# Optimization experiments

Measured on AMD Instinct MI355X. Metric: run time of the kernel, lower is better.

## Reference

```python
"""Streaming hybrid encoder trunk (YOCO-style dual path), DEPTH layers.

Layers 0..N_A-1 : chunked gMLP spatial-gating token mixer + squared-ReLU MLP.
Layers N_A..DEPTH-1 : chunked band attention (own chunk + 8 previous chunks of
    64 frames) with learned clipped relative-position bias, all attending to ONE
    shared K/V computed from the residual stream after the last gMLP layer.
Every sub-layer uses sandwich RMSNorm: x + post_norm(f(pre_norm(x))).
All mixing is chunk-causal with CHUNK = 64.

Inputs: x (BATCH, SEQ, D_MODEL) float32 plus parameters. Output: (BATCH, SEQ, D_MODEL).
"""
import jax, jax.numpy as jnp
from jax import lax

D_MODEL = 1024
BATCH = 4
SEQ = 4096
DEPTH = 4

CHUNK = 64
N_A_LAYERS = DEPTH // 2
N_B_LAYERS = DEPTH - N_A_LAYERS
GMLP_BLOCK = 128
GMLP_WIDTH = D_MODEL
GMLP_GROUPS = 8
GMLP_GROUP_DIM = GMLP_WIDTH // GMLP_GROUPS
ATTN_HEADS = 16
HEAD_DIM = D_MODEL // ATTN_HEADS
LEFT_CHUNKS = 8
BAND_CHUNKS = LEFT_CHUNKS + 1
BAND = BAND_CHUNKS * CHUNK
REL_CLIP = 256
FFN_HIDDEN = 4 * D_MODEL
RMS_EPS = 1e-6
LN_EPS = 1e-5
NEG_INF = -1e30


def rms_norm(x, g):
    xf = x.astype(jnp.float32)
    y = xf * lax.rsqrt(jnp.mean(xf * xf, axis=-1, keepdims=True) + RMS_EPS)
    return (y * g.astype(jnp.float32)).astype(x.dtype)


def layer_norm(x, g, b):
    xf = x.astype(jnp.float32)
    mu = jnp.mean(xf, axis=-1, keepdims=True)
    xc = xf - mu
    var = jnp.mean(xc * xc, axis=-1, keepdims=True)
    y = xc * lax.rsqrt(var + LN_EPS) * g.astype(jnp.float32) + b.astype(jnp.float32)
    return y.astype(x.dtype)


def gmlp_spatial_gating(h, w_in, ln_g, ln_b, w_s, b_s, w_out):
    """u * (W_s v + b) per 128-frame block and per channel group.
    h: (B,S,D); w_in: (D,2W); w_s: (G,128,128); b_s: (G,128); w_out: (W,D)."""
    bsz, seq, _ = h.shape
    nblk = seq // GMLP_BLOCK
    uv = jax.nn.gelu(h @ w_in)
    u, v = jnp.split(uv, 2, axis=-1)
    v = layer_norm(v, ln_g, ln_b)
    v = v.reshape(bsz, nblk, GMLP_BLOCK, GMLP_GROUPS, GMLP_GROUP_DIM)
    chunk_id = jnp.arange(GMLP_BLOCK) // CHUNK
    mask = chunk_id[:, None] >= chunk_id[None, :]
    w_masked = jnp.where(mask[None], w_s, jnp.zeros((), w_s.dtype))
    sv = jnp.einsum('gij,bnjgd->bnigd', w_masked, v)
    sv = sv + jnp.transpose(b_s)[None, None, :, :, None]
    gate = sv.reshape(bsz, seq, GMLP_WIDTH)
    return (u * gate) @ w_out


def shared_kv_band(h, kv_norm_g, w_k, w_v):
    """Shared K/V from the stream, gathered into per-chunk 9-chunk key bands.
    Returns k_band, v_band: (B,NC,BAND,H,Dh); valid: (NC,BAND) bool."""
    bsz, seq, _ = h.shape
    nc = seq // CHUNK
    hn = rms_norm(h, kv_norm_g)
    k = (hn @ w_k).reshape(bsz, nc, CHUNK, ATTN_HEADS, HEAD_DIM)
    v = (hn @ w_v).reshape(bsz, nc, CHUNK, ATTN_HEADS, HEAD_DIM)

    def band(t):
        tp = jnp.pad(t, ((0, 0), (LEFT_CHUNKS, 0), (0, 0), (0, 0), (0, 0)))
        tb = jnp.stack([tp[:, o:o + nc] for o in range(BAND_CHUNKS)], axis=2)
        return tb.reshape(bsz, nc, BAND, ATTN_HEADS, HEAD_DIM)

    key_chunk = jnp.arange(nc)[:, None] + jnp.arange(BAND_CHUNKS)[None, :] - LEFT_CHUNKS
    valid = jnp.repeat(key_chunk >= 0, CHUNK, axis=1)
    return band(k), band(v), valid


def relative_bias(table):
    """table: (H, 2*REL_CLIP+1) -> bias (H, CHUNK, BAND); distance = query pos - key pos."""
    q_pos = jnp.arange(CHUNK)[:, None] + LEFT_CHUNKS * CHUNK
    k_pos = jnp.arange(BAND)[None, :]
    idx = jnp.clip(q_pos - k_pos, -REL_CLIP, REL_CLIP) + REL_CLIP
    return table[:, idx]


def chunk_band_attention(h, w_q, rel_table, w_o, k_band, v_band, valid):
    """Each 64-frame query chunk attends to its own chunk and the 8 previous chunks."""
    bsz, seq, _ = h.shape
    nc = seq // CHUNK
    q = (h @ w_q).reshape(bsz, nc, CHUNK, ATTN_HEADS, HEAD_DIM)
    s = jnp.einsum('bcqhd,bckhd->bchqk', q, k_band).astype(jnp.float32)
    s = s * (HEAD_DIM ** -0.5) + relative_bias(rel_table).astype(jnp.float32)[None, None]
    s = jnp.where(valid[None, :, None, None, :], s, NEG_INF)
    p = jax.nn.softmax(s, axis=-1).astype(h.dtype)
    o = jnp.einsum('bchqk,bckhd->bcqhd', p, v_band).reshape(bsz, seq, D_MODEL)
    return o @ w_o


def sq_relu_mlp(h, w_up, w_down):
    return jnp.square(jax.nn.relu(h @ w_up)) @ w_down


def setup_inputs(seed: int = 0) -> dict:
    key = jax.random.key(seed)
    ks = jax.random.split(key, 16)
    nrm = jax.random.normal
    D, W, G, H = D_MODEL, GMLP_WIDTH, GMLP_GROUPS, ATTN_HEADS
    return {
        "x": nrm(ks[0], (BATCH, SEQ, D), jnp.float32),
        "norm_g": 1.0 + 0.1 * nrm(ks[1], (DEPTH, 4, D), jnp.float32),
        "a_w_in": nrm(ks[2], (N_A_LAYERS, D, 2 * W), jnp.float32) * D ** -0.5,
        "a_ln_g": 1.0 + 0.1 * nrm(ks[3], (N_A_LAYERS, W), jnp.float32),
        "a_ln_b": 0.02 * nrm(ks[4], (N_A_LAYERS, W), jnp.float32),
        "a_w_s": nrm(ks[5], (N_A_LAYERS, G, GMLP_BLOCK, GMLP_BLOCK), jnp.float32) * GMLP_BLOCK ** -0.5,
        "a_b_s": 1.0 + 0.1 * nrm(ks[6], (N_A_LAYERS, G, GMLP_BLOCK), jnp.float32),
        "a_w_out": nrm(ks[7], (N_A_LAYERS, W, D), jnp.float32) * W ** -0.5,
        "kv_norm_g": 1.0 + 0.1 * nrm(ks[8], (D,), jnp.float32),
        "w_k": nrm(ks[9], (D, D), jnp.float32) * D ** -0.5,
        "w_v": nrm(ks[10], (D, D), jnp.float32) * D ** -0.5,
        "b_w_q": nrm(ks[11], (N_B_LAYERS, D, D), jnp.float32) * D ** -0.5,
        "b_rel_bias": 0.5 * nrm(ks[12], (N_B_LAYERS, H, 2 * REL_CLIP + 1), jnp.float32),
        "b_w_o": nrm(ks[13], (N_B_LAYERS, D, D), jnp.float32) * D ** -0.5,
        "w_up": nrm(ks[14], (DEPTH, D, FFN_HIDDEN), jnp.float32) * D ** -0.5,
        "w_down": nrm(ks[15], (DEPTH, FFN_HIDDEN, D), jnp.float32) * FFN_HIDDEN ** -0.5,
    }


def reference(x, norm_g, a_w_in, a_ln_g, a_ln_b, a_w_s, a_b_s, a_w_out,
              kv_norm_g, w_k, w_v, b_w_q, b_rel_bias, b_w_o, w_up, w_down):
    h = x
    k_band = v_band = valid = None
    for layer in range(DEPTH):
        g = norm_g[layer]
        if layer < N_A_LAYERS:
            m = gmlp_spatial_gating(rms_norm(h, g[0]), a_w_in[layer], a_ln_g[layer],
                                    a_ln_b[layer], a_w_s[layer], a_b_s[layer], a_w_out[layer])
        else:
            if layer == N_A_LAYERS:
                k_band, v_band, valid = shared_kv_band(h, kv_norm_g, w_k, w_v)
            j = layer - N_A_LAYERS
            m = chunk_band_attention(rms_norm(h, g[0]), b_w_q[j], b_rel_bias[j], b_w_o[j],
                                     k_band, v_band, valid)
        h = h + rms_norm(m, g[1])
        f = sq_relu_mlp(rms_norm(h, g[2]), w_up[layer], w_down[layer])
        h = h + rms_norm(f, g[3])
    return h
```

## Files before the change

### kernel.hip

```cpp
#include <hip/hip_runtime.h>
#include <hip/hip_cooperative_groups.h>
#include <cstdio>
#include <cstdint>
namespace cg = cooperative_groups;
__device__ __forceinline__ int opaque_lane() { int l = __builtin_amdgcn_mbcnt_hi(~0u, __builtin_amdgcn_mbcnt_lo(~0u, 0u)); asm volatile("" : "+v"(l)); return l; }
template <class T> __device__ __forceinline__ T* opaque_ptr(T* p) { asm volatile("" : "+s"(p)); return p; }
namespace pg8 {
#define PG8_LAS __attribute__((address_space(3)))
typedef unsigned short bf16_t;
typedef short bf16x8 __attribute__((ext_vector_type(8)));
typedef float f32x4 __attribute__((ext_vector_type(4)));
typedef unsigned u32x4 __attribute__((ext_vector_type(4)));
constexpr int BM = 256, BK = 64, HALF = 128, HTB = HALF * BK * 2  , STAGE_BYTES = 8 * HTB, NXCD = 8, WGM = 8;

__host__ __device__ __forceinline__ int lds_byte(int r, int c) { const int st = (r >> 4) * 2 + (c >> 5), rr = r & 15, cc = c & 31, ob = rr * 64 + cc * 2; return st * 1024 + (ob ^ (((ob >> 9) & 1) << 5)); }
__host__ __device__ __forceinline__ void stage_rc(int b, int& R, int& C) { const int st = b / 1024, sb = b % 1024, swz = sb ^ (((sb >> 9) & 1) << 5); R = (st >> 1) * 16 + swz / 64; C = (st & 1) * 32 + (swz % 64) / 2; }
__host__ __device__ __forceinline__ int perm32(int rho) { const int n = rho >> 4, i = rho & 15; return 8 * (i >> 2) + 4 * n + (i & 3); }

struct Unit { int pm, pn; };
struct Gemm { const bf16_t* A; const bf16_t* Bt; int M, N, K; };

struct StaticOrder {
    int nM, nN, nwg, G, c;
    __host__ __device__ void init(int M, int N, int G_, int c_) { nM = M / BM; nN = N / BM; nwg = nM * nN; G = G_; c = c_; }
    __host__ __device__ bool next(int i, Unit& u) const {
        const long L = (long)i * G + c; if (L >= nwg) return false;
        int wgid = (int)L; { const int q = nwg / NXCD, r = nwg % NXCD, xcd = wgid % NXCD, off = wgid / NXCD; wgid = (xcd < r ? xcd * (q + 1) : r * (q + 1) + (xcd - r) * q) + off; }
        const int nig = WGM * nN, gid = wgid / nig, fm = gid * WGM, gsz = (nM - fm) < WGM ? (nM - fm) : WGM;
        u.pm = fm + ((wgid % nig) % gsz); u.pn = (wgid % nig) / gsz; return true;
    }
    __device__ __forceinline__ void a_ready(const Unit&) const {}
    __device__ __forceinline__ void done(const Unit&) const {}
};

__device__ __forceinline__ unsigned cvt_pk_bf16(float lo, float hi) { unsigned r; asm volatile("v_cvt_pk_bf16_f32 %0, %1, %2" : "=v"(r) : "v"(lo), "v"(hi)); return r; }
typedef float f32x2 __attribute__((ext_vector_type(2)));
typedef unsigned u32x2 __attribute__((ext_vector_type(2)));
__device__ __forceinline__ float gelu_tanh_f(float x) {
    const float u = x * (0.7978845608f + 0.0356774081f * x * x);
    const float e = __builtin_amdgcn_exp2f(-2.885390082f * u);
    return x * __builtin_amdgcn_rcpf(1.0f + e);
}
template <int ACT> __device__ __forceinline__ f32x4 act4(f32x4 v) {
    if (ACT == 1) { v[0] = gelu_tanh_f(v[0]); v[1] = gelu_tanh_f(v[1]); v[2] = gelu_tanh_f(v[2]); v[3] = gelu_tanh_f(v[3]); }
    if (ACT == 2) { v[0] = fmaxf(v[0], 0.f); v[1] = fmaxf(v[1], 0.f); v[2] = fmaxf(v[2], 0.f); v[3] = fmaxf(v[3], 0.f); v = v * v; }
    return v;
}
template <int ACT> struct EpiRow {
    static constexpr bool PERM = true, AFTER_DRAIN = false;
    bf16_t* O; bf16_t* O2; int ldc; int split_pn; const float* rs; float scale0;
    __device__ __forceinline__ void operator()(const f32x4 (&acc)[2][2][4][2], const Unit& u, int wr, int wc, int fr, int fq) const {
        const int row0 = u.pm * BM + wr * 64 + fr;
        bf16_t* base = O; int colt = u.pn * BM; float sc = scale0;
        if (u.pn >= split_pn) { base = O2; colt -= split_pn * BM; sc = 1.f; }
        const int col0 = colt + wc * 32 + 8 * fq;
#pragma unroll
        for (int ai = 0; ai < 2; ++ai)
#pragma unroll
            for (int m = 0; m < 4; ++m) {
                const int row = row0 + ai * HALF + m * 16;
                const float r = rs[row] * sc;
                bf16_t* rowp = base + (size_t)row * ldc + col0;
#pragma unroll
                for (int bj = 0; bj < 2; ++bj) {
                    const f32x4 v0 = act4<ACT>(acc[ai][bj][m][0] * r), v1 = act4<ACT>(acc[ai][bj][m][1] * r);
                    u32x4 w; w.x = cvt_pk_bf16(v0[0], v0[1]); w.y = cvt_pk_bf16(v0[2], v0[3]); w.z = cvt_pk_bf16(v1[0], v1[1]); w.w = cvt_pk_bf16(v1[2], v1[3]);
                    *(u32x4*)(rowp + bj * HALF) = w;
                }
            }
    }
};
template <int MODE> struct EpiCol {
    static constexpr bool PERM = true, AFTER_DRAIN = false;
    bf16_t* O; int ldc; const float* cs; float* psum; float* psq;
    __device__ __forceinline__ void operator()(const f32x4 (&acc)[2][2][4][2], const Unit& u, int wr, int wc, int fr, int fq) const {
        const int row0 = u.pm * BM + wr * 64 + fr, col0 = u.pn * BM + wc * 32 + 8 * fq;
        f32x4 sv[2][2], s1[2][2], s2[2][2];
#pragma unroll
        for (int bj = 0; bj < 2; ++bj)
#pragma unroll
            for (int n = 0; n < 2; ++n) { sv[bj][n] = *(const f32x4*)(cs + col0 + bj * HALF + 4 * n); s1[bj][n] = (f32x4){0.f, 0.f, 0.f, 0.f}; s2[bj][n] = (f32x4){0.f, 0.f, 0.f, 0.f}; }
#pragma unroll
        for (int ai = 0; ai < 2; ++ai)
#pragma unroll
            for (int m = 0; m < 4; ++m) {
                bf16_t* rowp = O + (size_t)(row0 + ai * HALF + m * 16) * ldc;
#pragma unroll
                for (int bj = 0; bj < 2; ++bj) {
                    if (MODE == 0) {
                        const f32x4 v0 = act4<1>(acc[ai][bj][m][0] * sv[bj][0]), v1 = act4<1>(acc[ai][bj][m][1] * sv[bj][1]);
                        s1[bj][0] += v0; s2[bj][0] += v0 * v0; s1[bj][1] += v1; s2[bj][1] += v1 * v1;
                        u32x4 w; w.x = cvt_pk_bf16(v0[0], v0[1]); w.y = cvt_pk_bf16(v0[2], v0[3]); w.z = cvt_pk_bf16(v1[0], v1[1]); w.w = cvt_pk_bf16(v1[2], v1[3]);
                        *(u32x4*)(rowp + col0 + bj * HALF) = w;
                    } else {
                        const f32x4 v0 = acc[ai][bj][m][0] * sv[bj][0], v1 = acc[ai][bj][m][1] * sv[bj][1];
                        const int gb = u.pn * BM + bj * HALF + wc * 32 + 16 * (fq >> 1) + 4 * (fq & 1);
                        u32x2 a, b; a.x = cvt_pk_bf16(v0[0], v0[1]); a.y = cvt_pk_bf16(v0[2], v0[3]); b.x = cvt_pk_bf16(v1[0], v1[1]); b.y = cvt_pk_bf16(v1[2], v1[3]);
                        *(u32x2*)(rowp + gb) = a; *(u32x2*)(rowp + gb + 8) = b;
                    }
                }
            }
        if (MODE == 0) {
#pragma unroll
            for (int bj = 0; bj < 2; ++bj)
#pragma unroll
                for (int n = 0; n < 2; ++n) {
#pragma unroll
                    for (int e = 0; e < 4; ++e) {
                        float a = s1[bj][n][e], b = s2[bj][n][e];
                        a += __shfl_xor(a, 1); b += __shfl_xor(b, 1); a += __shfl_xor(a, 2); b += __shfl_xor(b, 2);
                        a += __shfl_xor(a, 4); b += __shfl_xor(b, 4); a += __shfl_xor(a, 8); b += __shfl_xor(b, 8);
                        s1[bj][n][e] = a; s2[bj][n][e] = b;
                    }
                    if (fr == 0) {
                        const size_t po = (size_t)(u.pm * 2 + wr) * ldc + col0 + bj * HALF + 4 * n;
                        *(f32x4*)(psum + po) = s1[bj][n]; *(f32x4*)(psq + po) = s2[bj][n];
                    }
                }
        }
    }
};
struct EpiSq {
    static constexpr bool PERM = true, AFTER_DRAIN = false;
    bf16_t* O; int ldc; float* psq;
    __device__ __forceinline__ void operator()(const f32x4 (&acc)[2][2][4][2], const Unit& u, int wr, int wc, int fr, int fq) const {
        const int row0 = u.pm * BM + wr * 64 + fr, col0 = u.pn * BM + wc * 32 + 8 * fq;
#pragma unroll
        for (int ai = 0; ai < 2; ++ai)
#pragma unroll
            for (int m = 0; m < 4; ++m) {
                const int row = row0 + ai * HALF + m * 16;
                bf16_t* rowp = O + (size_t)row * ldc + col0;
                float s = 0.f;
#pragma unroll
                for (int bj = 0; bj < 2; ++bj) {
                    const f32x4 v0 = acc[ai][bj][m][0], v1 = acc[ai][bj][m][1];
                    s += (v0[0] * v0[0] + v0[1] * v0[1]) + (v0[2] * v0[2] + v0[3] * v0[3]) + (v1[0] * v1[0] + v1[1] * v1[1]) + (v1[2] * v1[2] + v1[3] * v1[3]);
                    u32x4 w; w.x = cvt_pk_bf16(v0[0], v0[1]); w.y = cvt_pk_bf16(v0[2], v0[3]); w.z = cvt_pk_bf16(v1[0], v1[1]); w.w = cvt_pk_bf16(v1[2], v1[3]);
                    *(u32x4*)(rowp + bj * HALF) = w;
                }
                s += __shfl_xor(s, 16); s += __shfl_xor(s, 32);
                if (fq == 0) psq[(size_t)row * 16 + u.pn * 4 + wc] = s;
            }
    }
};
template <class Epi, class Sched, bool ALIGN_EPI = false, bool SP2 = false>
__device__ __forceinline__ void gemm_phase(PG8_LAS unsigned char* lds, const Gemm g, const Sched& S, const Epi& E, const int wid) {
    const int lane = opaque_lane(), tid = wid * 64 + lane, wr = wid >> 2, wc = wid & 3, fr = lane & 15, fq = lane >> 4;
    const int K = g.K, nt = K / BK;
    unsigned voffA[2], voffB[2];
#pragma unroll
    for (int i = 0; i < 2; ++i) { int R, C; stage_rc(tid * 16 + i * 8192, R, C); const int Rb = Epi::PERM ? ((R & ~31) + perm32(R & 31)) : R;
        voffA[i] = (unsigned)(R * K + C) * 2u; voffB[i] = (unsigned)(Rb * K + C) * 2u; }
    const size_t kstep = (size_t)(BK * 2);
    const size_t hstep = (size_t)HALF * K * 2;
    const size_t tstep = 2 * hstep;
    const unsigned ldsw = (unsigned)wid * 1024u;
    const int aoff = lds_byte(wr * 64 + fr, fq * 8), boff = lds_byte(wc * 32 + fr, fq * 8);
#define PG8_SA(b, h) (((b) * 2 + (h)) * HTB)
#define PG8_SB(b, h) ((4 + (b) * 2 + (h)) * HTB)
#define PG8_STAGE(bufoff, gbase, voff) do { _Pragma("unroll") for (int _i = 0; _i < 2; ++_i) \
        __builtin_amdgcn_global_load_lds((const unsigned*)((const char*)(gbase) + (voff)[_i]), (PG8_LAS unsigned*)(lds + (bufoff) + ldsw + _i * 8192), 16, 0, 0); } while (0)
#define PG8_LDA(dst, b, h) do { _Pragma("unroll") for (int m = 0; m < 4; ++m) _Pragma("unroll") for (int k = 0; k < 2; ++k) dst[m][k] = *(const PG8_LAS bf16x8*)(lds + PG8_SA(b, h) + aoff + m * 2048 + k * 1024); } while (0)
#define PG8_LDB(dst, b, h) do { _Pragma("unroll") for (int n = 0; n < 2; ++n) _Pragma("unroll") for (int k = 0; k < 2; ++k) dst[n][k] = *(const PG8_LAS bf16x8*)(lds + PG8_SB(b, h) + boff + n * 2048 + k * 1024); } while (0)
#define PG8_MMA(ai, bj, At, Bt) do { __builtin_amdgcn_s_setprio(1); _Pragma("unroll") for (int m = 0; m < 4; ++m) _Pragma("unroll") for (int n = 0; n < 2; ++n) _Pragma("unroll") for (int k = 0; k < 2; ++k) \
        acc[ai][bj][m][n] = __builtin_amdgcn_mfma_f32_16x16x32_bf16(Bt[n][k], At[m][k], acc[ai][bj][m][n], 0, 0, 0); __builtin_amdgcn_s_setprio(0); } while (0)
#define PG8_WAIT_V(n) asm volatile("s_waitcnt vmcnt(" #n ")" ::: "memory")
#define PG8_WAIT_L(n) asm volatile("s_waitcnt lgkmcnt(" #n ")" ::: "memory")
#define PG8_BAR __builtin_amdgcn_s_barrier()
#define PG8_SCHED __builtin_amdgcn_sched_barrier(0)
    Unit cur, nxt; int ui = 0;
    if (!S.next(0, cur)) return;
    f32x4 acc[2][2][4][2];
#pragma unroll
    for (int a = 0; a < 2; ++a)
#pragma unroll
        for (int b = 0; b < 2; ++b)
#pragma unroll
            for (int m = 0; m < 4; ++m)
#pragma unroll
                for (int n = 0; n < 2; ++n) acc[a][b][m][n] = (f32x4){0.f, 0.f, 0.f, 0.f};
    bf16x8 At[4][2], B0[2][2], B1[2][2];
    const char* cA = (const char*)g.A + (size_t)cur.pm * tstep; const char* cB = (const char*)g.Bt + (size_t)cur.pn * tstep;
    S.a_ready(cur);
    if constexpr (SP2) {
        PG8_STAGE(PG8_SB(0, 0), cB, voffB); PG8_STAGE(PG8_SB(0, 1), cB + hstep, voffB); PG8_STAGE(PG8_SA(0, 0), cA, voffA); PG8_STAGE(PG8_SA(0, 1), cA + hstep, voffA);
        if (wr == 1) PG8_BAR;
        PG8_WAIT_V(2); PG8_BAR;
        PG8_STAGE(PG8_SB(1, 0), cB + kstep, voffB); PG8_STAGE(PG8_SA(1, 0), cA + kstep, voffA); PG8_STAGE(PG8_SB(1, 1), cB + hstep + kstep, voffB);
        PG8_WAIT_V(6); PG8_BAR;
    } else {
        PG8_STAGE(PG8_SB(0, 0), cB, voffB); PG8_STAGE(PG8_SA(0, 0), cA, voffA); PG8_STAGE(PG8_SB(0, 1), cB + hstep, voffB); PG8_STAGE(PG8_SA(0, 1), cA + hstep, voffA);
        if (wr == 1) PG8_BAR;
        PG8_WAIT_V(4); PG8_BAR;
        PG8_STAGE(PG8_SB(1, 0), cB + kstep, voffB); PG8_STAGE(PG8_SA(1, 0), cA + kstep, voffA); PG8_STAGE(PG8_SB(1, 1), cB + hstep + kstep, voffB);
        PG8_WAIT_V(6); PG8_BAR;
    }
    for (;;) {
        const bool has_next = S.next(ui + 1, nxt);
        const char* nA = has_next ? (const char*)g.A + (size_t)nxt.pm * tstep : cA; const char* nB = has_next ? (const char*)g.Bt + (size_t)nxt.pn * tstep : cB;
        for (int t = 0; t < nt; t += 2) {
            const bool last = (t == nt - 2);
            const char* a1 = cA + (size_t)(t + 1) * kstep;
            const char* a2 = last ? nA : cA + (size_t)(t + 2) * kstep; const char* b2 = last ? nB : cB + (size_t)(t + 2) * kstep;
            const char* a3 = a2 + kstep; const char* b3 = b2 + kstep;
            if (last && has_next) S.a_ready(nxt);
            if constexpr (SP2) {
            PG8_LDB(B0, 0, 0); PG8_LDB(B1, 0, 1); PG8_SCHED; PG8_LDA(At, 0, 0); PG8_STAGE(PG8_SA(1, 1), a1 + hstep, voffA);
            PG8_WAIT_V(8); PG8_WAIT_L(0); PG8_BAR; PG8_MMA(0, 0, At, B0); PG8_MMA(0, 1, At, B1); PG8_BAR; PG8_SCHED;
            PG8_LDA(At, 0, 1); PG8_STAGE(PG8_SB(0, 0), b2, voffB); PG8_STAGE(PG8_SB(0, 1), b2 + hstep, voffB); PG8_STAGE(PG8_SA(0, 0), a2, voffA);
            PG8_WAIT_V(8); PG8_WAIT_L(0); PG8_BAR; PG8_MMA(1, 0, At, B0); PG8_MMA(1, 1, At, B1); PG8_BAR; PG8_SCHED;
            PG8_LDB(B0, 1, 0); PG8_LDB(B1, 1, 1); PG8_SCHED; PG8_LDA(At, 1, 0); PG8_STAGE(PG8_SA(0, 1), a2 + hstep, voffA);
            PG8_WAIT_V(8); PG8_WAIT_L(0); PG8_BAR; PG8_MMA(0, 0, At, B0); PG8_MMA(0, 1, At, B1); PG8_BAR; PG8_SCHED;
            PG8_LDA(At, 1, 1); PG8_STAGE(PG8_SB(1, 0), b3, voffB); PG8_STAGE(PG8_SB(1, 1), b3 + hstep, voffB); PG8_STAGE(PG8_SA(1, 0), a3, voffA);
            PG8_WAIT_V(8); PG8_WAIT_L(0); PG8_BAR; PG8_MMA(1, 0, At, B0); PG8_MMA(1, 1, At, B1); PG8_BAR; PG8_SCHED;
            } else {
            PG8_LDB(B0, 0, 0); PG8_SCHED; PG8_LDA(At, 0, 0); PG8_STAGE(PG8_SA(1, 1), a1 + hstep, voffA);
            PG8_WAIT_L(8); PG8_BAR; PG8_WAIT_L(0); PG8_MMA(0, 0, At, B0); PG8_BAR; PG8_SCHED;
            PG8_LDB(B1, 0, 1); PG8_STAGE(PG8_SB(0, 0), b2, voffB);
            PG8_BAR; PG8_WAIT_L(0); PG8_MMA(0, 1, At, B1); PG8_BAR;
            PG8_LDA(At, 0, 1); PG8_STAGE(PG8_SA(0, 0), a2, voffA);
            PG8_BAR; PG8_WAIT_L(0); PG8_MMA(1, 0, At, B0); PG8_BAR; PG8_SCHED;
            PG8_STAGE(PG8_SB(0, 1), b2 + hstep, voffB);
            PG8_WAIT_V(6); PG8_BAR; PG8_MMA(1, 1, At, B1); PG8_BAR;
            PG8_LDB(B0, 1, 0); PG8_SCHED; PG8_LDA(At, 1, 0); PG8_STAGE(PG8_SA(0, 1), a2 + hstep, voffA);
            PG8_WAIT_L(8); PG8_BAR; PG8_WAIT_L(0); PG8_MMA(0, 0, At, B0); PG8_BAR; PG8_SCHED;
            PG8_LDB(B1, 1, 1); PG8_STAGE(PG8_SB(1, 0), b3, voffB);
            PG8_BAR; PG8_WAIT_L(0); PG8_MMA(0, 1, At, B1); PG8_BAR;
            PG8_LDA(At, 1, 1); PG8_STAGE(PG8_SA(1, 0), a3, voffA);
            PG8_BAR; PG8_WAIT_L(0); PG8_MMA(1, 0, At, B0); PG8_BAR; PG8_SCHED;
            PG8_STAGE(PG8_SB(1, 1), b3 + hstep, voffB);
            PG8_WAIT_V(6); PG8_BAR; PG8_MMA(1, 1, At, B1); PG8_BAR;
            }
        }
        if constexpr (ALIGN_EPI) { if (wr == 0) PG8_BAR; }
        if constexpr (!Epi::AFTER_DRAIN) { E(acc, cur, wr, wc, fr, fq); S.done(cur); }
        if (!has_next) break;
#pragma unroll
        for (int a = 0; a < 2; ++a)
#pragma unroll
            for (int b = 0; b < 2; ++b)
#pragma unroll
                for (int m = 0; m < 4; ++m)
#pragma unroll
                    for (int n = 0; n < 2; ++n) acc[a][b][m][n] = (f32x4){0.f, 0.f, 0.f, 0.f};
        cur = nxt; cA = nA; cB = nB; ++ui;
        if constexpr (ALIGN_EPI) { if (wr == 1) PG8_BAR; }
    }
    PG8_WAIT_V(0);
    if constexpr (!ALIGN_EPI) { if (wr == 0) PG8_BAR; }
    PG8_BAR;
// ... 69 lines not shown
    float* out; unsigned char* ws;
};

__device__ __forceinline__ void convert_layer(const Params& P, int layer, LAS float* scr, int gw, int NGW, int lane) {
    unsigned char* ws = opaque_ptr(P.ws);
    const float* g = P.norm_g + (size_t)layer * 4 * D;
    const int q1 = NGW / 4;
    if (layer < 2) {
        convert_job(P.a_w_in + (size_t)layer * D * 2048, g, D, 2048, (bf16_t*)(ws + WS_WA), 0, scr, gw, NGW, lane);
        convert_job(P.a_w_out + (size_t)layer * D * D, nullptr, D, D, (bf16_t*)(ws + WS_WB), 2 * q1, scr, gw, NGW, lane);
    } else {
        const int j = layer - 2;
        convert_job(P.b_w_q + (size_t)j * D * D, g, D, D, (bf16_t*)(ws + WS_WA), 0, scr, gw, NGW, lane);
        if (layer == 2) {
            convert_job(P.w_k, P.kv_norm_g, D, D, (bf16_t*)(ws + WS_WA) + (size_t)D * D, q1, scr, gw, NGW, lane);
            convert_job(P.w_v, P.kv_norm_g, D, D, (bf16_t*)(ws + WS_WA) + (size_t)2 * D * D, 2 * q1, scr, gw, NGW, lane);
        }
        convert_job(P.b_w_o + (size_t)j * D * D, nullptr, D, D, (bf16_t*)(ws + WS_WB), 3 * q1, scr, gw, NGW, lane);
    }
    convert_job(P.w_up + (size_t)layer * D * FF, g + 2 * D, D, FF, (bf16_t*)(ws + WS_WUP), 0, scr, gw, NGW, lane);
    convert_job(P.w_down + (size_t)layer * FF * D, nullptr, FF, D, (bf16_t*)(ws + WS_WDN), 0, scr, gw, NGW, lane);
}

__device__ __forceinline__ void rowpass0(int gw, int NGW, int lane, const float* x, bf16_t* hb, float* rstd) {
    for (int row0 = gw * 4; row0 < M; row0 += NGW * 4) {
        f32x4 hv[4][4]; float sq[4];
#pragma unroll
        for (int rr = 0; rr < 4; ++rr)
#pragma unroll
            for (int j = 0; j < 4; ++j) hv[rr][j] = *(const f32x4*)(x + (size_t)(row0 + rr) * D + 4 * lane + 256 * j);
#pragma unroll
        for (int rr = 0; rr < 4; ++rr) { float s = 0.f;
#pragma unroll
            for (int j = 0; j < 4; ++j) s += (hv[rr][j][0] * hv[rr][j][0] + hv[rr][j][1] * hv[rr][j][1]) + (hv[rr][j][2] * hv[rr][j][2] + hv[rr][j][3] * hv[rr][j][3]);
            sq[rr] = s; }
#pragma unroll
        for (int o = 1; o < 64; o <<= 1) { sq[0] += __shfl_xor(sq[0], o); sq[1] += __shfl_xor(sq[1], o); sq[2] += __shfl_xor(sq[2], o); sq[3] += __shfl_xor(sq[3], o); }
        if (lane < 4) { const float sv = lane == 0 ? sq[0] : lane == 1 ? sq[1] : lane == 2 ? sq[2] : sq[3]; rstd[row0 + lane] = 1.0f / sqrtf(sv * (1.0f / D) + 1e-6f); }
#pragma unroll
        for (int rr = 0; rr < 4; ++rr)
#pragma unroll
            for (int j = 0; j < 4; ++j) { u32x2 w; w.x = pk2(hv[rr][j][0], hv[rr][j][1]); w.y = pk2(hv[rr][j][2], hv[rr][j][3]); *(u32x2*)(hb + (size_t)(row0 + rr) * D + 4 * lane + 256 * j) = w; }
    }
}
__device__ __forceinline__ void rowpass(int gw, int NGW, int lane, bf16_t* hb, const bf16_t* mb, const float* psq, const float* g, float* rstd, float* fout) {
    f32x4 gv[4];
#pragma unroll
    for (int j = 0; j < 4; ++j) gv[j] = *(const f32x4*)(g + 4 * lane + 256 * j);
    for (int row0 = gw * 4; row0 < M; row0 += NGW * 4) {
        float mq = psq[(size_t)row0 * 16 + lane];
        u32x2 mr[4][4], hr[4][4];
#pragma unroll
        for (int rr = 0; rr < 4; ++rr)
#pragma unroll
            for (int j = 0; j < 4; ++j) { const size_t o = (size_t)(row0 + rr) * D + 4 * lane + 256 * j; mr[rr][j] = *(const u32x2*)(mb + o); hr[rr][j] = *(const u32x2*)(hb + o); }
        mq += __shfl_xor(mq, 1); mq += __shfl_xor(mq, 2); mq += __shfl_xor(mq, 4); mq += __shfl_xor(mq, 8);
        float sq[4]; f32x4 hv[4][4];
#pragma unroll
        for (int rr = 0; rr < 4; ++rr) {
            const float rm = 1.0f / sqrtf(__shfl(mq, 16 * rr) * (1.0f / D) + 1e-6f);
            float s = 0.f;
#pragma unroll
            for (int j = 0; j < 4; ++j) {
                f32x4 mv, h0; mv[0] = bflo(mr[rr][j].x); mv[1] = bfhi(mr[rr][j].x); mv[2] = bflo(mr[rr][j].y); mv[3] = bfhi(mr[rr][j].y);
                h0[0] = bflo(hr[rr][j].x); h0[1] = bfhi(hr[rr][j].x); h0[2] = bflo(hr[rr][j].y); h0[3] = bfhi(hr[rr][j].y);
                hv[rr][j] = h0 + mv * rm * gv[j];
                s += (hv[rr][j][0] * hv[rr][j][0] + hv[rr][j][1] * hv[rr][j][1]) + (hv[rr][j][2] * hv[rr][j][2] + hv[rr][j][3] * hv[rr][j][3]);
            }
            sq[rr] = s;
        }
        if (fout) {
#pragma unroll
            for (int rr = 0; rr < 4; ++rr)
#pragma unroll
                for (int j = 0; j < 4; ++j) *(f32x4*)(fout + (size_t)(row0 + rr) * D + 4 * lane + 256 * j) = hv[rr][j];
        } else {
#pragma unroll
            for (int o = 1; o < 64; o <<= 1) { sq[0] += __shfl_xor(sq[0], o); sq[1] += __shfl_xor(sq[1], o); sq[2] += __shfl_xor(sq[2], o); sq[3] += __shfl_xor(sq[3], o); }
            if (lane < 4) { const float sv = lane == 0 ? sq[0] : lane == 1 ? sq[1] : lane == 2 ? sq[2] : sq[3]; rstd[row0 + lane] = 1.0f / sqrtf(sv * (1.0f / D) + 1e-6f); }
#pragma unroll
            for (int rr = 0; rr < 4; ++rr)
#pragma unroll
                for (int j = 0; j < 4; ++j) { u32x2 w; w.x = pk2(hv[rr][j][0], hv[rr][j][1]); w.y = pk2(hv[rr][j][2], hv[rr][j][3]); *(u32x2*)(hb + (size_t)(row0 + rr) * D + 4 * lane + 256 * j) = w; }
        }
    }
}

__device__ __forceinline__ void gate_phase(LAS unsigned char* lds, int vcu, int G, const bf16_t* U, const bf16_t* VT, const float* psum, const float* psq,
                                           const float* lng, const float* lnb, const float* wsp, const float* bsp, bf16_t* UG, const int wave) {
    const int lane = opaque_lane(), tid = wave * 64 + lane, fr = lane & 15, fq = lane >> 4;
    LAS bf16_t* tile = (LAS bf16_t*)lds;
    LAS float* st = (LAS float*)(lds + 36864);
    for (int unit = vcu; unit < 1024; unit += G) {
        const int nb = unit >> 3, g = unit & 7, tok0 = nb * 128;
        __syncthreads();
        if (tid < 128) {
            float s = 0.f, q = 0.f;
#pragma unroll
            for (int p = 0; p < 8; ++p) { s += psum[(size_t)p * M + tok0 + tid]; q += psq[(size_t)p * M + tok0 + tid]; }
            const float mu = s * (1.0f / 1024), var = q * (1.0f / 1024) - mu * mu;
            st[2 * tid] = mu; st[2 * tid + 1] = 1.0f / sqrtf(fmaxf(var, 0.f) + 1e-5f);
        }
        __syncthreads();
#pragma unroll
        for (int r = 0; r < 4; ++r) {
            const int q = tid + 512 * r, d = q >> 4, jc = q & 15;
            const u32x4 raw = *(const u32x4*)(VT + (size_t)(g * 128 + d) * M + tok0 + 8 * jc);
            const float lg = lng[g * 128 + d], lb = lnb[g * 128 + d];
            const f32x4 s0 = *(const LAS f32x4*)(st + 16 * jc), s1 = *(const LAS f32x4*)(st + 16 * jc + 4), s2 = *(const LAS f32x4*)(st + 16 * jc + 8), s3 = *(const LAS f32x4*)(st + 16 * jc + 12);
            u32x4 o;
            o.x = pk2((bflo(raw.x) - s0[0]) * s0[1] * lg + lb, (bfhi(raw.x) - s0[2]) * s0[3] * lg + lb);
            o.y = pk2((bflo(raw.y) - s1[0]) * s1[1] * lg + lb, (bfhi(raw.y) - s1[2]) * s1[3] * lg + lb);
            o.z = pk2((bflo(raw.z) - s2[0]) * s2[1] * lg + lb, (bfhi(raw.z) - s2[2]) * s2[3] * lg + lb);
            o.w = pk2((bflo(raw.w) - s3[0]) * s3[1] * lg + lb, (bfhi(raw.w) - s3[2]) * s3[3] * lg + lb);
            *(LAS u32x4*)(tile + d * 136 + 8 * jc) = o;
        }
        __syncthreads();
        const int i0 = 16 * wave, nk = wave < 4 ? 2 : 4;
        bf16x8 wm[4];
#pragma unroll
        for (int ks = 0; ks < 4; ++ks) {
            u32x4 w = (u32x4){0u, 0u, 0u, 0u};
            if (ks < nk) { const float* wp = wsp + ((size_t)g * 128 + i0 + fr) * 128 + 32 * ks + 8 * fq; const f32x4 a = *(const f32x4*)wp, b = *(const f32x4*)(wp + 4);
                w.x = pk2(a[0], a[1]); w.y = pk2(a[2], a[3]); w.z = pk2(b[0], b[1]); w.w = pk2(b[2], b[3]); }
            wm[ks] = __builtin_bit_cast(bf16x8, w);
        }
        const float bias = bsp[g * 128 + i0 + fr];
#pragma unroll
        for (int dt = 0; dt < 8; ++dt) {
            f32x4 acc = (f32x4){0.f, 0.f, 0.f, 0.f};
#pragma unroll
            for (int ks = 0; ks < 4; ++ks) if (ks < nk) {
                const bf16x8 a = *(const LAS bf16x8*)(tile + (16 * dt + fr) * 136 + 32 * ks + 8 * fq);
                acc = __builtin_amdgcn_mfma_f32_16x16x32_bf16(a, wm[ks], acc, 0, 0, 0);
            }
            const size_t off = (size_t)(tok0 + i0 + fr) * D + g * 128 + 16 * dt + 4 * fq;
            const u32x2 uu = *(const u32x2*)(U + off);
            u32x2 o; o.x = pk2(bflo(uu.x) * (acc[0] + bias), bfhi(uu.x) * (acc[1] + bias)); o.y = pk2(bflo(uu.y) * (acc[2] + bias), bfhi(uu.y) * (acc[3] + bias));
            *(u32x2*)(UG + off) = o;
        }
    }
}

__device__ __forceinline__ int crow(int r, int hi) { return (r & 3) + 8 * (r >> 2) + 4 * hi; }
__device__ __forceinline__ bf16x8 ldg16(const bf16_t* base, unsigned byte_off) { return *(const bf16x8*)((const char*)base + byte_off); }
__device__ __forceinline__ void attn_phase(LAS unsigned char* lds, int vcu, int G, const bf16_t* Q, const bf16_t* K, const bf16_t* VTp, const float* tblg, bf16_t* O, const int wave) {
    const int lane = opaque_lane(), tid = wave * 64 + lane, r32 = lane & 31, hi = lane >> 5;
    LAS float* tb = (LAS float*)lds;
    __syncthreads();
    for (int i = tid; i < NH * 513; i += 512) { const int h = i / 513, j = i - h * 513; tb[h * 516 + j] = tblg[i] * LOG2E; }
    __syncthreads();
    const int gw = vcu * 8 + wave, NGW = G * 8;
    const unsigned rowoff = (unsigned)(r32 * D + 8 * hi) * 2u;
    const unsigned voff = (unsigned)r32 * (unsigned)(M * 2) + 16u * hi;
    for (int idx = gw; idx < NBATCH * 64 * NH; idx += NGW) {
        const int h = idx & 15, c = (idx >> 4) & 63, b = idx >> 10;
        const int tok0 = b * SEQ + c * 64;
        const bf16_t* Qu = Q + (size_t)tok0 * D + h * 64;
        bf16x8 qf[2][4];
#pragma unroll
        for (int qh = 0; qh < 2; ++qh)
#pragma unroll
            for (int d0 = 0; d0 < 4; ++d0) qf[qh][d0] = ldg16(Qu + (size_t)qh * 32 * D + 16 * d0, rowoff);
        f32x16 o[2][2];
#pragma unroll
        for (int a = 0; a < 2; ++a)
#pragma unroll
            for (int e = 0; e < 2; ++e)
#pragma unroll
                for (int r = 0; r < 16; ++r) o[a][e][r] = 0.f;
        float mref[2] = {-1e30f, -1e30f}, lsum[2] = {0.f, 0.f};
        const LAS float* tbh = tb + h * 516;
        const int kc0 = c > 8 ? c - 8 : 0;
        const int nsteps = 2 * (c - kc0 + 1);
        const int ktok0 = b * SEQ + kc0 * 64;
        const bf16_t* Ku = K + (size_t)ktok0 * D + h * 64;
        const bf16_t* Vu = VTp + (size_t)(h * 64) * M + ktok0;
        bf16x8 kf[4];
#pragma unroll
        for (int d0 = 0; d0 < 4; ++d0) kf[d0] = ldg16(Ku + 16 * d0, rowoff);
#pragma unroll 1
        for (int st = 0; st < nsteps; ++st) {
            bf16x8 vf[2][2];
#pragma unroll
            for (int e = 0; e < 2; ++e)
#pragma unroll
                for (int s2 = 0; s2 < 2; ++s2) vf[e][s2] = ldg16(Vu + (size_t)(32 * e) * M + 32 * st + 16 * s2, voff);
            f32x16 p[2];
#pragma unroll
            for (int qh = 0; qh < 2; ++qh) {
                f32x16 acc;
#pragma unroll
                for (int r = 0; r < 16; ++r) acc[r] = 0.f;
#pragma unroll
                for (int d0 = 0; d0 < 4; ++d0) acc = __builtin_amdgcn_mfma_f32_32x32x16_bf16(kf[d0], qf[qh][d0], acc, 0, 0, 0);
                p[qh] = acc;
            }
            if (st + 1 < nsteps) {
#pragma unroll
                for (int d0 = 0; d0 < 4; ++d0) kf[d0] = ldg16(Ku + (size_t)(32 * (st + 1)) * D + 16 * d0, rowoff);
            }
            const int dc = c - kc0 - (st >> 1), kh = st & 1;
            if (dc >= 5) {
                const float bc = tbh[512];
#pragma unroll
                for (int qh = 0; qh < 2; ++qh)
#pragma unroll
                    for (int r = 0; r < 16; ++r) p[qh][r] += bc;
            } else {
                const int dbase = 64 * dc - 32 * kh + r32 - 4 * hi + 256;
#pragma unroll
                for (int qh = 0; qh < 2; ++qh)
#pragma unroll
                    for (int r = 0; r < 16; ++r) {
                        int di = dbase + 32 * qh - ((r & 3) + 8 * (r >> 2));
                        di = di > 512 ? 512 : di;
                        p[qh][r] += tbh[di];
                    }
            }
            bf16x8 pb[2][2];
#pragma unroll
            for (int qh = 0; qh < 2; ++qh) {
                float mt = p[qh][0];
#pragma unroll
                for (int r = 1; r < 16; ++r) mt = fmaxf(mt, p[qh][r]);
                mt = fmaxf(mt, __shfl_xor(mt, 32));
                const float mn = fmaxf(mref[qh], mt), f = __builtin_amdgcn_exp2f(mref[qh] - mn);
                mref[qh] = mn; lsum[qh] *= f;
#pragma unroll
                for (int e = 0; e < 2; ++e)
#pragma unroll
                    for (int r = 0; r < 16; ++r) o[qh][e][r] *= f;
                float sm = 0.f;
#pragma unroll
                for (int r = 0; r < 16; ++r) { const float pe = __builtin_amdgcn_exp2f(p[qh][r] - mn); p[qh][r] = pe; sm += pe; }
                lsum[qh] += sm;
#pragma unroll
                for (int s2 = 0; s2 < 2; ++s2) {
                    const int r0 = 8 * s2;
                    u32x4 w; w.x = pk2(p[qh][r0 + 0], p[qh][r0 + 1]); w.y = pk2(p[qh][r0 + 2], p[qh][r0 + 3]); w.z = pk2(p[qh][r0 + 4], p[qh][r0 + 5]); w.w = pk2(p[qh][r0 + 6], p[qh][r0 + 7]);
                    pb[qh][s2] = __builtin_bit_cast(bf16x8, w);
                }
            }
#pragma unroll
            for (int e = 0; e < 2; ++e)
#pragma unroll
                for (int s2 = 0; s2 < 2; ++s2)
#pragma unroll
                    for (int qh = 0; qh < 2; ++qh) o[qh][e] = __builtin_amdgcn_mfma_f32_32x32x16_bf16(vf[e][s2], pb[qh][s2], o[qh][e], 0, 0, 0);
        }
#pragma unroll
        for (int qh = 0; qh < 2; ++qh) {
            const float lt = lsum[qh] + __shfl_xor(lsum[qh], 32), inv = 1.0f / lt;
            char* op = (char*)(O + (size_t)(tok0 + 32 * qh) * D + h * 64) + (unsigned)(r32 * D + 4 * hi) * 2u;
#pragma unroll
            for (int e = 0; e < 2; ++e)
#pragma unroll
                for (int a = 0; a < 4; ++a) {
                    u32x2 w; w.x = pk2(o[qh][e][4 * a + 0] * inv, o[qh][e][4 * a + 1] * inv); w.y = pk2(o[qh][e][4 * a + 2] * inv, o[qh][e][4 * a + 3] * inv);
                    *(u32x2*)(op + (32 * e + 8 * a) * 2) = w;
                }
        }
    }
}

#define XB_TMO      128
#define XB_XCNT(j)  (256  + 64 * (j))
#define XB_XSUB(j)  (1280 + 64 * (j))
#define XB_XGEN(j)  (2304 + 64 * (j))
#define XB_TOP      3328
#define XB_TOPGEN   3392
#define XCD_BAR_WORDS 3456
#define XB_SPIN_CAP (1u << 18)

__device__ __forceinline__ unsigned xb_ld(unsigned* p)              { return __hip_atomic_load(p, __ATOMIC_RELAXED, __HIP_MEMORY_SCOPE_AGENT); }
__device__ __forceinline__ unsigned xb_add(unsigned* p, unsigned v) { return __hip_atomic_fetch_add(p, v, __ATOMIC_RELAXED, __HIP_MEMORY_SCOPE_AGENT); }
__device__ __forceinline__ unsigned xb_xcc_id() { return (unsigned)__builtin_amdgcn_s_getreg((3 << 11) | 20) & 0xFu; }
#define XB_SPIN(cond, bar) do { unsigned _sp = 0; while (cond) { __builtin_amdgcn_s_sleep(1); \
    if ((++_sp & 255u) == 0u) { if (xb_ld(&(bar)[XB_TMO])) break; if (_sp > XB_SPIN_CAP) { atomicAdd(&(bar)[XB_TMO], 1u); break; } } } } while (0)

struct XcdBarrier {
    unsigned* bar; unsigned x;
    volatile LAS unsigned* st;
};

__device__ __forceinline__ XcdBarrier xcd_barrier_post(unsigned* bar, volatile LAS unsigned* st) {
    XcdBarrier b; b.bar = bar; b.x = xb_xcc_id(); b.st = st;
    if (threadIdx.x == 0) (void)xb_add(&bar[XB_XCNT(b.x)], 1u);
    return b;
}
__device__ __forceinline__ void xcd_barrier_complete(unsigned* bar, unsigned x, unsigned& nloc, unsigned& nx) {
    const unsigned G = gridDim.x * gridDim.y * gridDim.z;
    unsigned sum, cnt, mine, sp = 0u;
    for (;;) {
        sum = 0u; cnt = 0u; mine = 0u;
#pragma unroll
        for (unsigned j = 0; j < 16; ++j) { const unsigned c = xb_ld(&bar[XB_XCNT(j)]); sum += c; cnt += (c > 0u) ? 1u : 0u; mine = (j == x) ? c : mine; }
        if (sum == G) break;
        __builtin_amdgcn_s_sleep(1);
        if ((++sp & 255u) == 0u) { if (xb_ld(&bar[XB_TMO])) break; if (sp > XB_SPIN_CAP) { atomicAdd(&bar[XB_TMO], 1u); break; } }
    }
    nloc = mine > 0u ? mine : 1u; nx = cnt > 0u ? cnt : 1u;
}

__device__ __forceinline__ void xcd_barrier(const XcdBarrier& b) {
    asm volatile("s_waitcnt vmcnt(0)" ::: "memory");
    __syncthreads();
    if (threadIdx.x == 0) {
        unsigned* bar = b.bar;
        __builtin_amdgcn_s_waitcnt(0);
        unsigned nloc = b.st[0], nx = b.st[1];
        if (nloc == 0u) { xcd_barrier_complete(bar, b.x, nloc, nx); b.st[0] = nloc; b.st[1] = nx; }
        const unsigned old = xb_add(&bar[XB_XSUB(b.x)], 1u);
        const unsigned gen = old / nloc;
        if (old + 1u == (gen + 1u) * nloc) {
            __builtin_amdgcn_fence(__ATOMIC_RELEASE, "agent");
            asm volatile("s_waitcnt vmcnt(0)" ::: "memory");
            const unsigned og = xb_add(&bar[XB_TOP], 1u);
            const unsigned tg = og / nx;
            if (og + 1u == (tg + 1u) * nx) xb_add(&bar[XB_TOPGEN], 1u);
            else XB_SPIN(xb_ld(&bar[XB_TOPGEN]) == tg, bar);
            __builtin_amdgcn_fence(__ATOMIC_ACQUIRE, "agent");
            xb_add(&bar[XB_XGEN(b.x)], 1u);
            asm volatile("s_waitcnt vmcnt(0)" ::: "memory");
        } else {
            XB_SPIN(xb_ld(&bar[XB_XGEN(b.x)]) == gen, bar);
            __builtin_amdgcn_fence(__ATOMIC_ACQUIRE, "agent");
            asm volatile("s_waitcnt vmcnt(0)" ::: "memory");
        }
    }
    __syncthreads();
}

#define WSB(off) (opaque_ptr(P.ws) + (off))
__global__ void __launch_bounds__(512, 2) mega_fwd(Params P) {
    extern __shared__ __attribute__((aligned(16))) unsigned char lds_raw[];
    LAS unsigned char* lds = (LAS unsigned char*)lds_raw;
    const int wave = __builtin_amdgcn_readfirstlane((int)threadIdx.x >> 6);
    const int G = gridDim.x, bx = blockIdx.x;
    const int vcu = (G % 8 == 0) ? (bx % 8) * (G / 8) + bx / 8 : bx;
    const int gw = vcu * 8 + wave, NGW = G * 8;
    LAS float* scr = (LAS float*)(lds + wave * 16384);
    volatile LAS unsigned* misc = (volatile LAS unsigned*)(lds + LDS_MISC);
    if (threadIdx.x < 2) misc[threadIdx.x] = 0u;
    __syncthreads();
    const XcdBarrier bar = xcd_barrier_post((unsigned*)(P.ws + WS_BAR), misc);

    convert_layer(P, 0, scr, gw, NGW, opaque_lane());
    rowpass0(gw, NGW, opaque_lane(), P.x, (bf16_t*)WSB(WS_HB), (float*)WSB(WS_RSTD));
    cg::this_grid().sync();

#pragma unroll 1
    for (int layer = 0; layer < 4; ++layer) {
        const float* g = P.norm_g + (size_t)layer * 4 * D;
        if (layer < 2) {
            {
                unsigned char* ws = WSB(0);
                pg8::Gemm gm{(bf16_t*)(ws + WS_HB), (bf16_t*)(ws + WS_WA), M, D, D}; pg8::StaticOrder S; S.init(M, D, G, bx);
                pg8::EpiRow<1> E{(bf16_t*)(ws + WS_U), nullptr, D, 1 << 20, (float*)(ws + WS_RSTD), 1.0f};
                pg8::gemm_phase<pg8::EpiRow<1>, pg8::StaticOrder, true, true>(lds, gm, S, E, wave);
            }
            {
                unsigned char* ws = WSB(0);
                pg8::Gemm gm{(bf16_t*)(ws + WS_WA) + (size_t)D * D, (bf16_t*)(ws + WS_HB), D, M, D}; pg8::StaticOrder S; S.init(D, M, G, bx);
                pg8::EpiCol<0> E{(bf16_t*)(ws + WS_VT), M, (float*)(ws + WS_RSTD), (float*)(ws + WS_LNS), (float*)(ws + WS_LNQ)};
                pg8::gemm_phase<pg8::EpiCol<0>, pg8::StaticOrder, true, true>(lds, gm, S, E, wave);
            }
        } else {
            {
                unsigned char* ws = WSB(0);
                const int N = layer == 2 ? 2 * D : D;
                pg8::Gemm gm{(bf16_t*)(ws + WS_HB), (bf16_t*)(ws + WS_WA), M, N, D}; pg8::StaticOrder S; S.init(M, N, G, bx);
                pg8::EpiRow<0> E{(bf16_t*)(ws + WS_Q), (bf16_t*)(ws + WS_K), D, 4, (float*)(ws + WS_RSTD), QSCALE};
                pg8::gemm_phase<pg8::EpiRow<0>, pg8::StaticOrder, true, true>(lds, gm, S, E, wave);
            }
            if (layer == 2) {
                unsigned char* ws = WSB(0);
                pg8::Gemm gm{(bf16_t*)(ws + WS_WA) + (size_t)2 * D * D, (bf16_t*)(ws + WS_HB), D, M, D}; pg8::StaticOrder S; S.init(D, M, G, bx);
                pg8::EpiCol<1> E{(bf16_t*)(ws + WS_VTA), M, (float*)(ws + WS_RSTD), nullptr, nullptr};
                pg8::gemm_phase<pg8::EpiCol<1>, pg8::StaticOrder, true, true>(lds, gm, S, E, wave);
            }
        }
        xcd_barrier(bar);
        if (layer < 2) {
            unsigned char* ws = WSB(0);
            gate_phase(lds, vcu, G, (const bf16_t*)(ws + WS_U), (const bf16_t*)(ws + WS_VT), (const float*)(ws + WS_LNS), (const float*)(ws + WS_LNQ), P.a_ln_g + layer * D, P.a_ln_b + layer * D,
                       P.a_w_s + (size_t)layer * 8 * 128 * 128, P.a_b_s + layer * 8 * 128, (bf16_t*)(ws + WS_UG), wave);
        } else {
            unsigned char* ws = WSB(0);
            attn_phase(lds, vcu, G, (const bf16_t*)(ws + WS_Q), (const bf16_t*)(ws + WS_K), (const bf16_t*)(ws + WS_VTA), P.b_rel + (size_t)(layer - 2) * NH * 513, (bf16_t*)(ws + WS_O), wave);
        }
        xcd_barrier(bar);
        {
// ... 50 lines not shown
```

Before: 1.894 ms.

## Store K/V in fragment-blocked layout, lazily rescale softmax, fold bias into MFMA init

The K and V-transposed GEMM epilogues now write into a per-(32-token, head) blocked layout that matches the attention MFMA fragments. This lets the attention loop fetch each fragment with one contiguous 16-byte-per-lane load instead of strided row gathers. The online softmax now rescales only when some lane's running max grows by more than 8, which skips most of the exp and multiply work on the accumulators. The constant far-distance bias is folded into the MFMA accumulator initial value. The lazy rescale lets the unnormalised exponentials grow to about 2^8 before normalisation, which slightly changes numerics. The new layout must match the reader exactly.

```diff
diff --git a/kernel.hip b/kernel.hip
--- a/kernel.hip
+++ b/kernel.hip
@@ -52,7 +52,8 @@
     __device__ __forceinline__ void operator()(const f32x4 (&acc)[2][2][4][2], const Unit& u, int wr, int wc, int fr, int fq) const {
         const int row0 = u.pm * BM + wr * 64 + fr;
         bf16_t* base = O; int colt = u.pn * BM; float sc = scale0;
-        if (u.pn >= split_pn) { base = O2; colt -= split_pn * BM; sc = 1.f; }
+        bool ksplit = false;
+        if (u.pn >= split_pn) { base = O2; colt -= split_pn * BM; sc = 1.f; ksplit = true; }
         const int col0 = colt + wc * 32 + 8 * fq;
 #pragma unroll
         for (int ai = 0; ai < 2; ++ai)
@@ -65,7 +66,10 @@
                 for (int bj = 0; bj < 2; ++bj) {
                     const f32x4 v0 = act4<ACT>(acc[ai][bj][m][0] * r), v1 = act4<ACT>(acc[ai][bj][m][1] * r);
                     u32x4 w; w.x = cvt_pk_bf16(v0[0], v0[1]); w.y = cvt_pk_bf16(v0[2], v0[3]); w.z = cvt_pk_bf16(v1[0], v1[1]); w.w = cvt_pk_bf16(v1[2], v1[3]);
-                    *(u32x4*)(rowp + bj * HALF) = w;
+                    if (ksplit) {
+                        const int ck = col0 + bj * HALF, hh = ck >> 6, ch = (ck >> 3) & 7;
+                        *(u32x4*)(base + ((size_t)(row >> 5) * 16 + hh) * 2048 + (ch * 32 + (row & 31)) * 8) = w;
+                    } else *(u32x4*)(rowp + bj * HALF) = w;
                 }
             }
     }
@@ -94,9 +98,11 @@
                         *(u32x4*)(rowp + col0 + bj * HALF) = w;
                     } else {
                         const f32x4 v0 = acc[ai][bj][m][0] * sv[bj][0], v1 = acc[ai][bj][m][1] * sv[bj][1];
-                        const int gb = u.pn * BM + bj * HALF + wc * 32 + 16 * (fq >> 1) + 4 * (fq & 1);
+                        const int chn = row0 + ai * HALF + m * 16, hh = chn >> 6, dd = chn & 63;
+                        const int t32 = (u.pn * BM + bj * HALF + wc * 32) >> 5, s2 = fq >> 1;
+                        bf16_t* blk = O + ((size_t)t32 * 16 + hh) * 2048 + ((((dd >> 5) * 2 + s2) * 2) * 32 + (dd & 31)) * 8 + 4 * (fq & 1);
                         u32x2 a, b; a.x = cvt_pk_bf16(v0[0], v0[1]); a.y = cvt_pk_bf16(v0[2], v0[3]); b.x = cvt_pk_bf16(v1[0], v1[1]); b.y = cvt_pk_bf16(v1[2], v1[3]);
-                        *(u32x2*)(rowp + gb) = a; *(u32x2*)(rowp + gb + 8) = b;
+                        *(u32x2*)(blk) = a; *(u32x2*)(blk + 256) = b;
                     }
                 }
             }
@@ -472,7 +478,7 @@
     __syncthreads();
     const int gw = vcu * 8 + wave, NGW = G * 8;
     const unsigned rowoff = (unsigned)(r32 * D + 8 * hi) * 2u;
-    const unsigned voff = (unsigned)r32 * (unsigned)(M * 2) + 16u * hi;
+    const unsigned loff = (unsigned)lane * 16u;
     for (int idx = gw; idx < NBATCH * 64 * NH; idx += NGW) {
         const int h = idx & 15, c = (idx >> 4) & 63, b = idx >> 10;
         const int tok0 = b * SEQ + c * 64;
@@ -494,71 +500,78 @@
         const int kc0 = c > 8 ? c - 8 : 0;
         const int nsteps = 2 * (c - kc0 + 1);
         const int ktok0 = b * SEQ + kc0 * 64;
-        const bf16_t* Ku = K + (size_t)ktok0 * D + h * 64;
-        const bf16_t* Vu = VTp + (size_t)(h * 64) * M + ktok0;
+        const bf16_t* Ku = K + ((size_t)(ktok0 >> 5) * 16 + h) * 2048;
+        const bf16_t* Vu = VTp + ((size_t)(ktok0 >> 5) * 16 + h) * 2048;
         bf16x8 kf[4];
 #pragma unroll
-        for (int d0 = 0; d0 < 4; ++d0) kf[d0] = ldg16(Ku + 16 * d0, rowoff);
+        for (int d0 = 0; d0 < 4; ++d0) kf[d0] = ldg16(Ku + 512 * d0, loff);
 #pragma unroll 1
         for (int st = 0; st < nsteps; ++st) {
             bf16x8 vf[2][2];
 #pragma unroll
             for (int e = 0; e < 2; ++e)
 #pragma unroll
-                for (int s2 = 0; s2 < 2; ++s2) vf[e][s2] = ldg16(Vu + (size_t)(32 * e) * M + 32 * st + 16 * s2, voff);
+                for (int s2 = 0; s2 < 2; ++s2) vf[e][s2] = ldg16(Vu + (size_t)st * 32768 + (e * 2 + s2) * 512, loff);
+            const int dc = c - kc0 - (st >> 1), kh = st & 1;
+            const float binit = dc >= 5 ? tbh[512] : 0.f;
             f32x16 p[2];
 #pragma unroll
             for (int qh = 0; qh < 2; ++qh) {
                 f32x16 acc;
 #pragma unroll
-                for (int r = 0; r < 16; ++r) acc[r] = 0.f;
+                for (int r = 0; r < 16; ++r) acc[r] = binit;
 #pragma unroll
                 for (int d0 = 0; d0 < 4; ++d0) acc = __builtin_amdgcn_mfma_f32_32x32x16_bf16(kf[d0], qf[qh][d0], acc, 0, 0, 0);
                 p[qh] = acc;
             }
             if (st + 1 < nsteps) {
 #pragma unroll
-                for (int d0 = 0; d0 < 4; ++d0) kf[d0] = ldg16(Ku + (size_t)(32 * (st + 1)) * D + 16 * d0, rowoff);
-            }
-            const int dc = c - kc0 - (st >> 1), kh = st & 1;
-            if (dc >= 5) {
-                const float bc = tbh[512];
-#pragma unroll
-                for (int qh = 0; qh < 2; ++qh)
-#pragma unroll
-                    for (int r = 0; r < 16; ++r) p[qh][r] += bc;
-            } else {
+                for (int d0 = 0; d0 < 4; ++d0) kf[d0] = ldg16(Ku + (size_t)(st + 1) * 32768 + 512 * d0, loff);
+            }
+            if (dc < 5) {
                 const int dbase = 64 * dc - 32 * kh + r32 - 4 * hi + 256;
 #pragma unroll
-                for (int qh = 0; qh < 2; ++qh)
+                for (int qh = 0; qh < 2; ++qh) {
+                    f32x16 bv;
 #pragma unroll
                     for (int r = 0; r < 16; ++r) {
                         int di = dbase + 32 * qh - ((r & 3) + 8 * (r >> 2));
                         di = di > 512 ? 512 : di;
-                        p[qh][r] += tbh[di];
+                        bv[r] = tbh[di];
                     }
+                    p[qh] = p[qh] + bv;
+                }
+            }
+            float mt[2];
+#pragma unroll
+            for (int qh = 0; qh < 2; ++qh) {
+                float a = fmaxf(fmaxf(p[qh][0], p[qh][1]), p[qh][2]), b2 = fmaxf(fmaxf(p[qh][3], p[qh][4]), p[qh][5]);
+                a = fmaxf(fmaxf(a, p[qh][6]), p[qh][7]); b2 = fmaxf(fmaxf(b2, p[qh][8]), p[qh][9]);
+                a = fmaxf(fmaxf(a, p[qh][10]), p[qh][11]); b2 = fmaxf(fmaxf(b2, p[qh][12]), p[qh][13]);
+                a = fmaxf(fmaxf(a, p[qh][14]), p[qh][15]);
+                a = fmaxf(a, b2);
+                mt[qh] = fmaxf(a, __shfl_xor(a, 32));
+            }
+            if (__any((mt[0] > mref[0] + 8.0f) || (mt[1] > mref[1] + 8.0f))) {
+#pragma unroll
+                for (int qh = 0; qh < 2; ++qh) {
+                    const float mn = fmaxf(mref[qh], mt[qh]), f = __builtin_amdgcn_exp2f(mref[qh] - mn);
+                    mref[qh] = mn; lsum[qh] *= f;
+                    o[qh][0] = o[qh][0] * f; o[qh][1] = o[qh][1] * f;
+                }
             }
             bf16x8 pb[2][2];
 #pragma unroll
             for (int qh = 0; qh < 2; ++qh) {
-                float mt = p[qh][0];
-#pragma unroll
-                for (int r = 1; r < 16; ++r) mt = fmaxf(mt, p[qh][r]);
-                mt = fmaxf(mt, __shfl_xor(mt, 32));
-                const float mn = fmaxf(mref[qh], mt), f = __builtin_amdgcn_exp2f(mref[qh] - mn);
-                mref[qh] = mn; lsum[qh] *= f;
-#pragma unroll
-                for (int e = 0; e < 2; ++e)
-#pragma unroll
-                    for (int r = 0; r < 16; ++r) o[qh][e][r] *= f;
-                float sm = 0.f;
-#pragma unroll
-                for (int r = 0; r < 16; ++r) { const float pe = __builtin_amdgcn_exp2f(p[qh][r] - mn); p[qh][r] = pe; sm += pe; }
-                lsum[qh] += sm;
+                f32x16 e = p[qh] - mref[qh];
+#pragma unroll
+                for (int r = 0; r < 16; ++r) e[r] = __builtin_amdgcn_exp2f(e[r]);
+                const f32x4 q4 = (f32x4){e[0], e[1], e[2], e[3]} + (f32x4){e[4], e[5], e[6], e[7]} + (f32x4){e[8], e[9], e[10], e[11]} + (f32x4){e[12], e[13], e[14], e[15]};
+                lsum[qh] += (q4[0] + q4[1]) + (q4[2] + q4[3]);
 #pragma unroll
                 for (int s2 = 0; s2 < 2; ++s2) {
                     const int r0 = 8 * s2;
-                    u32x4 w; w.x = pk2(p[qh][r0 + 0], p[qh][r0 + 1]); w.y = pk2(p[qh][r0 + 2], p[qh][r0 + 3]); w.z = pk2(p[qh][r0 + 4], p[qh][r0 + 5]); w.w = pk2(p[qh][r0 + 6], p[qh][r0 + 7]);
+                    u32x4 w; w.x = pk2(e[r0 + 0], e[r0 + 1]); w.y = pk2(e[r0 + 2], e[r0 + 3]); w.z = pk2(e[r0 + 4], e[r0 + 5]); w.w = pk2(e[r0 + 6], e[r0 + 7]);
                     pb[qh][s2] = __builtin_bit_cast(bf16x8, w);
                 }
             }
```

After: 1.827 ms. 3.6% less time.
